# Performance work log

Measured on AMD Instinct MI355X. Metric: run time of the kernel, lower is better.

Reference implementation:

```python
import math
import jax, jax.numpy as jnp
from jax import lax

D_MODEL = 1024
BATCH = 4
SEQ = 8192
DEPTH = 2

GRID_W = 64
CTX_LEN = 256
HEAD_DIM = 64
N_HEADS = D_MODEL // HEAD_DIM
NA_HEADS = N_HEADS // 2
GQA_Q_HEADS = N_HEADS - NA_HEADS
GQA_KV_HEADS = GQA_Q_HEADS // 4
WIN_R = 8
WIN_C = 16
DIFF_HEADS = N_HEADS // 2
DIFF_V_DIM = 2 * HEAD_DIM
D_FF = -(-8 * D_MODEL // (3 * 256)) * 256
Q_BLOCK = 128
ROPE_THETA = 10000.0
EPS = 1e-6
N_MOD = 6

NA_WIDTH = NA_HEADS * HEAD_DIM
GQA_Q_WIDTH = GQA_Q_HEADS * HEAD_DIM
GQA_KV_WIDTH = GQA_KV_HEADS * HEAD_DIM
PAR_IN = 3 * NA_WIDTH + GQA_Q_WIDTH + 2 * GQA_KV_WIDTH
PAR_SPLITS = (NA_WIDTH, 2 * NA_WIDTH, 3 * NA_WIDTH, 3 * NA_WIDTH + GQA_Q_WIDTH,
              3 * NA_WIDTH + GQA_Q_WIDTH + GQA_KV_WIDTH)
PAR_OUT = (NA_HEADS + GQA_Q_HEADS) * HEAD_DIM
DIFF_IN = 3 * DIFF_HEADS * 2 * HEAD_DIM
DIFF_OUT = DIFF_HEADS * DIFF_V_DIM


def rms_norm(x, gain=None):
    xf = x.astype(jnp.float32)
    y = xf * lax.rsqrt(jnp.mean(xf * xf, axis=-1, keepdims=True) + EPS)
    if gain is not None:
        y = y * gain.astype(jnp.float32)
    return y.astype(x.dtype)


def ada_params(cond, w, b):
    m = jax.nn.silu(cond) @ w + b
    return jnp.split(m[..., None, :], N_MOD, axis=-1)


def modulate(h, shift, scale):
    return h * (1.0 + scale) + shift


def axial_angles(n_tokens):
    t = jnp.arange(n_tokens)
    row = (t // GRID_W).astype(jnp.float32)
    col = (t % GRID_W).astype(jnp.float32)
    n_freq = HEAD_DIM // 4
    inv = ROPE_THETA ** (-jnp.arange(n_freq, dtype=jnp.float32) / n_freq)
    ang = jnp.concatenate([row[:, None] * inv, col[:, None] * inv], axis=-1)
    return jnp.cos(ang), jnp.sin(ang)


def apply_rope(x, cos, sin):
    xf = x.astype(jnp.float32).reshape(x.shape[:-1] + (HEAD_DIM // 2, 2))
    x1, x2 = xf[..., 0], xf[..., 1]
    out = jnp.stack([x1 * cos - x2 * sin, x1 * sin + x2 * cos], axis=-1)
    return out.reshape(x.shape).astype(x.dtype)


def to_heads(t, n_heads):
    b, l, _ = t.shape
    return t.reshape(b, l, n_heads, -1).transpose(0, 2, 1, 3)


def merge_heads(o):
    b, h, l, d = o.shape
    return o.transpose(0, 2, 1, 3).reshape(b, l, h * d)


def grouped_attention(q, k, v):
    b, hq, lq, dh = q.shape
    hkv = k.shape[1]
    qg = q.reshape(b, hkv, hq // hkv, lq, dh)
    s = jnp.einsum('bhgqd,bhkd->bhgqk', qg, k).astype(jnp.float32) * (dh ** -0.5)
    p = jax.nn.softmax(s, axis=-1).astype(v.dtype)
    return jnp.einsum('bhgqk,bhkd->bhgqd', p, v).reshape(b, hq, lq, v.shape[-1])


def sweep_queries(attend, *qs):
    b, h, l, _ = qs[0].shape
    nb = l // Q_BLOCK
    blocks = tuple(q.reshape(b, h, nb, Q_BLOCK, q.shape[-1]).transpose(2, 0, 1, 3, 4) for q in qs)
    out = lax.map(lambda blk: attend(*blk), blocks)
    return out.transpose(1, 2, 0, 3, 4).reshape(b, h, l, out.shape[-1])


def neighbourhood_attention(q, k, v, kc, vc, rpb):
    b, h, l, dh = q.shape
    rows = l // GRID_W
    kr = min(WIN_R, rows)
    scale = dh ** -0.5
    qg = q.reshape(b, h, rows, GRID_W, dh)
    kg = k.reshape(b, h, rows, GRID_W, dh)
    vg = v.reshape(b, h, rows, GRID_W, dh)
    cols = jnp.arange(GRID_W)
    col_start = jnp.clip(cols - WIN_C // 2, 0, GRID_W - WIN_C)
    col_idx = col_start[:, None] + jnp.arange(WIN_C)[None, :]
    col_bias = rpb[:, :, col_idx - cols[:, None] + (WIN_C - 1)]
    n_win = kr * WIN_C

    def row_block(r):
        rs = jnp.clip(r - kr // 2, 0, rows - kr)
        q_r = lax.dynamic_index_in_dim(qg, r, axis=2, keepdims=False)
        k_rows = lax.dynamic_slice_in_dim(kg, rs, kr, axis=2)
        v_rows = lax.dynamic_slice_in_dim(vg, rs, kr, axis=2)
        k_win = k_rows[:, :, :, col_idx]
        v_win = v_rows[:, :, :, col_idx]
        row_off = rs + jnp.arange(kr) - r + (WIN_R - 1)
        bias = jnp.take(col_bias, row_off, axis=1).transpose(0, 2, 1, 3)
        s_win = jnp.einsum('bhqd,bhrqjd->bhqrj', q_r, k_win).astype(jnp.float32) * scale + bias[None].astype(jnp.float32)
        s_ctx = jnp.einsum('bhqd,bhkd->bhqk', q_r, kc).astype(jnp.float32) * scale
        p = jax.nn.softmax(jnp.concatenate([s_win.reshape(b, h, GRID_W, n_win), s_ctx], axis=-1), axis=-1)
        p = p.astype(v.dtype)
        p_win = p[..., :n_win].reshape(b, h, GRID_W, kr, WIN_C)
        p_ctx = p[..., n_win:]
        return (jnp.einsum('bhqrj,bhrqjd->bhqd', p_win, v_win)
                + jnp.einsum('bhqk,bhkd->bhqd', p_ctx, vc))

    out = lax.map(row_block, jnp.arange(rows))
    return out.transpose(1, 2, 0, 3, 4).reshape(b, h, l, dh)


def parallel_mixer(h, hc, w_in, w_out, rpb, q_gain, k_gain, cos, sin, need_ctx):
    def split(p):
        nq, nk, nv, gq, gk, gv = jnp.split(p, PAR_SPLITS, axis=-1)
        return (to_heads(nq, NA_HEADS), to_heads(nk, NA_HEADS), to_heads(nv, NA_HEADS),
                rms_norm(to_heads(gq, GQA_Q_HEADS), q_gain), rms_norm(to_heads(gk, GQA_KV_HEADS), k_gain),
                to_heads(gv, GQA_KV_HEADS))
    nq, nk, nv, gq, gk, gv = split(h @ w_in)
    cnq, cnk, cnv, cgq, cgk, cgv = split(hc @ w_in)
    gq = apply_rope(gq, cos, sin)
    gk = apply_rope(gk, cos, sin)
    out_na = neighbourhood_attention(nq, nk, nv, cnk, cnv, rpb)
    k_all = jnp.concatenate([cgk, gk], axis=2)
    v_all = jnp.concatenate([cgv, gv], axis=2)
    out_gqa = sweep_queries(lambda qb: grouped_attention(qb, k_all, v_all), gq)
    y = merge_heads(jnp.concatenate([out_na, out_gqa], axis=1)) @ w_out
    yc = None
    if need_ctx:
        yc_na = grouped_attention(cnq, cnk, cnv)
        yc_g = grouped_attention(cgq, cgk, cgv)
        yc = merge_heads(jnp.concatenate([yc_na, yc_g], axis=1)) @ w_out
    return y, yc


def diff_mixer(h, hc, w_in, w_out, lq1, lk1, lq2, lk2, subln_gain, lambda_init, cos, sin, need_ctx):
    def split(p):
        b, l, _ = p.shape
        q, k, v = jnp.split(p, 3, axis=-1)
        q = q.reshape(b, l, DIFF_HEADS, 2, HEAD_DIM).transpose(0, 2, 3, 1, 4)
        k = k.reshape(b, l, DIFF_HEADS, 2, HEAD_DIM).transpose(0, 2, 3, 1, 4)
        v = v.reshape(b, l, DIFF_HEADS, DIFF_V_DIM).transpose(0, 2, 1, 3)
        return q[:, :, 0], q[:, :, 1], k[:, :, 0], k[:, :, 1], v
    lam = (jnp.exp(jnp.sum(lq1.astype(jnp.float32) * lk1.astype(jnp.float32)))
           - jnp.exp(jnp.sum(lq2.astype(jnp.float32) * lk2.astype(jnp.float32))) + lambda_init)
    scale = HEAD_DIM ** -0.5

    def attend(a1, a2, k1, k2, v):
        s1 = jnp.einsum('bhqd,bhkd->bhqk', a1, k1).astype(jnp.float32) * scale
        s2 = jnp.einsum('bhqd,bhkd->bhqk', a2, k2).astype(jnp.float32) * scale
        p = jax.nn.softmax(s1, axis=-1) - lam * jax.nn.softmax(s2, axis=-1)
        return jnp.einsum('bhqk,bhkd->bhqd', p.astype(v.dtype), v)

    def finish(o):
        return merge_heads(rms_norm(o, subln_gain) * (1.0 - lambda_init)) @ w_out

    q1, q2, k1, k2, v = split(h @ w_in)
    cq1, cq2, ck1, ck2, cv = split(hc @ w_in)
    q1, q2, k1, k2 = (apply_rope(t, cos, sin) for t in (q1, q2, k1, k2))
    k1a = jnp.concatenate([ck1, k1], axis=2)
    k2a = jnp.concatenate([ck2, k2], axis=2)
    va = jnp.concatenate([cv, v], axis=2)
    y = finish(sweep_queries(lambda a1, a2: attend(a1, a2, k1a, k2a, va), q1, q2))
    yc = None
    if need_ctx:
        yc = finish(attend(cq1, cq2, ck1, ck2, cv))
    return y, yc


def swiglu(h, w_gate, w_up, w_down):
    return (jax.nn.silu(h @ w_gate) * (h @ w_up)) @ w_down


def setup_inputs(seed: int = 0) -> dict:
    key = jax.random.key(seed)
    ks = jax.random.split(key, 22)
    n_par = (DEPTH + 1) // 2
    n_diff = DEPTH // 2
    nrm = lambda k, shape: jax.random.normal(k, shape, jnp.float32)
    w = lambda k, shape, fan_in: nrm(k, shape) * fan_in ** -0.5
    gain = lambda k, shape: 1.0 + 0.01 * nrm(k, shape)
    return {
        "x": nrm(ks[0], (BATCH, SEQ, D_MODEL)),
        "c": nrm(ks[1], (BATCH, D_MODEL)),
        "ctx": nrm(ks[2], (BATCH, CTX_LEN, D_MODEL)),
        "c_ctx": nrm(ks[3], (D_MODEL,)),
        "ada_w": 0.5 * w(ks[4], (DEPTH, D_MODEL, N_MOD * D_MODEL), D_MODEL),
        "ada_b": 0.01 * nrm(ks[5], (DEPTH, N_MOD * D_MODEL)),
        "ffn_w_gate": w(ks[6], (DEPTH, D_MODEL, D_FF), D_MODEL),
        "ffn_w_up": w(ks[7], (DEPTH, D_MODEL, D_FF), D_MODEL),
        "ffn_w_down": w(ks[8], (DEPTH, D_FF, D_MODEL), D_FF),
        "par_w_in": w(ks[9], (n_par, D_MODEL, PAR_IN), D_MODEL),
        "par_w_out": w(ks[10], (n_par, PAR_OUT, D_MODEL), PAR_OUT),
        "na_rpb": 0.02 * nrm(ks[11], (n_par, NA_HEADS, 2 * WIN_R - 1, 2 * WIN_C - 1)),
        "gqa_q_gain": gain(ks[12], (n_par, HEAD_DIM)),
        "gqa_k_gain": gain(ks[13], (n_par, HEAD_DIM)),
        "diff_w_in": w(ks[14], (n_diff, D_MODEL, DIFF_IN), D_MODEL),
        "diff_w_out": w(ks[15], (n_diff, DIFF_OUT, D_MODEL), DIFF_OUT),
        "diff_lambda_q1": 0.1 * nrm(ks[16], (n_diff, HEAD_DIM)),
        "diff_lambda_k1": 0.1 * nrm(ks[17], (n_diff, HEAD_DIM)),
        "diff_lambda_q2": 0.1 * nrm(ks[18], (n_diff, HEAD_DIM)),
        "diff_lambda_k2": 0.1 * nrm(ks[19], (n_diff, HEAD_DIM)),
        "diff_subln_gain": gain(ks[20], (n_diff, DIFF_V_DIM)),
        "final_norm_gain": gain(ks[21], (D_MODEL,)),
    }


def reference(x, c, ctx, c_ctx, ada_w, ada_b, ffn_w_gate, ffn_w_up, ffn_w_down,
              par_w_in, par_w_out, na_rpb, gqa_q_gain, gqa_k_gain,
              diff_w_in, diff_w_out, diff_lambda_q1, diff_lambda_k1, diff_lambda_q2, diff_lambda_k2,
              diff_subln_gain, final_norm_gain):
    cos, sin = axial_angles(x.shape[1])
    xc = ctx
    for l in range(DEPTH):
        need_ctx = l < DEPTH - 1
        sh1, sc1, g1, sh2, sc2, g2 = ada_params(c, ada_w[l], ada_b[l])
        csh1, csc1, cg1, csh2, csc2, cg2 = ada_params(c_ctx, ada_w[l], ada_b[l])
        h = modulate(rms_norm(x), sh1, sc1)
        hc = modulate(rms_norm(xc), csh1, csc1)
        i = l // 2
        if l % 2 == 0:
            y, yc = parallel_mixer(h, hc, par_w_in[i], par_w_out[i], na_rpb[i], gqa_q_gain[i], gqa_k_gain[i],
                                   cos, sin, need_ctx)
        else:
            lambda_init = 0.8 - 0.6 * math.exp(-0.3 * l)
            y, yc = diff_mixer(h, hc, diff_w_in[i], diff_w_out[i], diff_lambda_q1[i], diff_lambda_k1[i],
                               diff_lambda_q2[i], diff_lambda_k2[i], diff_subln_gain[i], lambda_init,
                               cos, sin, need_ctx)
        x = x + g1 * y
        x = x + g2 * swiglu(modulate(rms_norm(x), sh2, sc2), ffn_w_gate[l], ffn_w_up[l], ffn_w_down[l])
        if need_ctx:
            xc = xc + cg1 * yc
            xc = xc + cg2 * swiglu(modulate(rms_norm(xc), csh2, csc2), ffn_w_gate[l], ffn_w_up[l], ffn_w_down[l])
    return rms_norm(x, final_norm_gain)
```

## Files before the change

### kernel.hip

```cpp
#include <hip/hip_runtime.h>
#include <hip/hip_cooperative_groups.h>
#include <cstdio>
#include <cstdint>
namespace cg = cooperative_groups;
namespace pg8 {
#define PG8_LAS __attribute__((address_space(3)))
typedef unsigned short bf16_t;
typedef short bf16x8 __attribute__((ext_vector_type(8)));
typedef float f32x4 __attribute__((ext_vector_type(4)));
typedef unsigned u32x4 __attribute__((ext_vector_type(4)));
constexpr int BM = 256, BK = 64, HALF = 128, HTB = HALF * BK * 2  , STAGE_BYTES = 8 * HTB, NXCD = 8, WGM = 8;

__host__ __device__ __forceinline__ int lds_byte(int r, int c) { const int st = (r >> 4) * 2 + (c >> 5), rr = r & 15, cc = c & 31, ob = rr * 64 + cc * 2; return st * 1024 + (ob ^ (((ob >> 9) & 1) << 5)); }
__host__ __device__ __forceinline__ void stage_rc(int b, int& R, int& C) { const int st = b / 1024, sb = b % 1024, swz = sb ^ (((sb >> 9) & 1) << 5); R = (st >> 1) * 16 + swz / 64; C = (st & 1) * 32 + (swz % 64) / 2; }
__host__ __device__ __forceinline__ int perm32(int rho) { const int n = rho >> 4, i = rho & 15; return 8 * (i >> 2) + 4 * n + (i & 3); }

struct Unit { int pm, pn, kc; };
struct Gemm { const bf16_t* A; const bf16_t* Bt; int M, N, K, ld; };

struct StaticOrder {
    static constexpr bool OPAQUE_NT = false;
    int nM, nN, nwg, G, c, skip;
    __host__ __device__ void init(int M, int N, int G_, int c_, int skip_ = 0) { skip = skip_; nM = skip ? 128 : M / BM; nN = N / BM; nwg = nM * nN; G = G_; c = c_; }
    __host__ __device__ bool next(int i, Unit& u) const {
// ... 335 lines not shown
  kf[4]=*(const __attribute__((address_space(3))) bf16x8*)(kp+4096); kf[5]=*(const __attribute__((address_space(3))) bf16x8*)(kp+4608);
  kf[6]=*(const __attribute__((address_space(3))) bf16x8*)(kp+6144); kf[7]=*(const __attribute__((address_space(3))) bf16x8*)(kp+6656);
}
__device__ __forceinline__ void kload2(bf16x8*kf,lds_cptr kp,int j){ kf[2*j]=*(const __attribute__((address_space(3))) bf16x8*)(kp+j*2048); kf[2*j+1]=*(const __attribute__((address_space(3))) bf16x8*)(kp+j*2048+512); }
__device__ __forceinline__ s16x4 vtr(lds_cptr p){ return __builtin_bit_cast(s16x4,__builtin_amdgcn_ds_read_tr16_b64_v4i16((__attribute__((address_space(3))) v4i16_t*)p)); }
__device__ __forceinline__ float rowmax(const f32x16&p0,const f32x16&p1){
  float a=max3f(p0[0],p0[1],p1[0]),b=max3f(p0[2],p0[3],p1[1]);a=max3f(a,p1[2],p1[3]);
  #pragma unroll
  for(int r=4;r<16;r+=4){a=max3f(a,p0[r],p0[r+1]);b=max3f(b,p0[r+2],p0[r+3]);a=max3f(a,p1[r],p1[r+1]);b=max3f(b,p1[r+2],p1[r+3]);}
  const float m=max2f(a,b);
  auto rr=__builtin_amdgcn_permlane32_swap(__float_as_uint(m),__float_as_uint(m),false,false);
  return max2f(__uint_as_float(rr[0]),__uint_as_float(rr[1]));
}
__device__ __forceinline__ void pv(f32x16*o,int vb,bf16x8 pa0,bf16x8 pa1,bf16x8 pa2,bf16x8 pa3){
  #pragma unroll
  for(int d0=0;d0<2;++d0){s16x4 lo[4],hi[4];
    #pragma unroll
    for(int ks=0;ks<4;++ks){
      asm volatile("ds_read_b64_tr_b16 %0,%1 offset:%c2":"=&v"(lo[ks]):"v"(vb),"i"(d0*4096+ks*1024):"memory");
      asm volatile("ds_read_b64_tr_b16 %0,%1 offset:%c2":"=&v"(hi[ks]):"v"(vb),"i"(d0*4096+ks*1024+512):"memory");}
    asm volatile("s_waitcnt lgkmcnt(0)":::"memory");SBAR();
    #define PK(k) (bf16x8){lo[k][0],lo[k][1],lo[k][2],lo[k][3],hi[k][0],hi[k][1],hi[k][2],hi[k][3]}
    o[d0]=__builtin_amdgcn_mfma_f32_32x32x16_bf16(pa0,PK(0),o[d0],0,0,0);
    o[d0]=__builtin_amdgcn_mfma_f32_32x32x16_bf16(pa1,PK(1),o[d0],0,0,0);
    o[d0]=__builtin_amdgcn_mfma_f32_32x32x16_bf16(pa2,PK(2),o[d0],0,0,0);
    o[d0]=__builtin_amdgcn_mfma_f32_32x32x16_bf16(pa3,PK(3),o[d0],0,0,0);
    #undef PK
  }
}

#ifndef ATTN_STORE16
#define ATTN_STORE16(p,v) (*(u32x4*)(p)=(v))
#endif
template<int MODE,int THRL> __device__ __forceinline__ void attn_unit(const bf16*Qw0,int PQ,const bf16*__restrict__ Kh,int PK,const bf16*__restrict__ Vh,int PV,bf16*Ow0,int PO,int NT,int nabase,int nar0,const float*rpbh,char*shm){
  int tid_=threadIdx.x; asm volatile("":"+v"(tid_));
  const int tid=tid_,lane=tid&63,r32=lane&31,hi=lane>>5; const int wid=__builtin_amdgcn_readfirstlane(tid>>6);
  const bf16*Qw=Qw0+(long)wid*QBLK*PQ;
  const unsigned lds0=(unsigned)(uintptr_t)shm;
  float*wsf=(float*)(shm+LDS_WS)+wid*64;
  const bf16*ksrc=Kh+(long)lane*PK+wid*8;
  const bf16*vsrc=Vh+(long)(16*(wid&3)+(lane>>2))*PV+(wid>>2)*32+(lane&3)*8;
  const unsigned kdst=lds0+LDS_K+wid*1024, vdst=lds0+LDS_V+wid*1024;
  #define KROW(t) ((t)*KVBLK+((MODE==1&&(t)>=4)?nabase*64:0))
  #define DMA_K(t,slot) glds16(ksrc+(long)KROW(t)*PK,(unsigned)__builtin_amdgcn_readfirstlane(kdst+(slot)))
  #define DMA_V(t,slot) do{ glds16(vsrc+(long)KROW(t)*PV,(unsigned)__builtin_amdgcn_readfirstlane(vdst+2*(slot))); if(MODE==2)glds16(vsrc+(long)KROW(t)*PV+64,(unsigned)__builtin_amdgcn_readfirstlane(vdst+2*(slot)+SLOTB)); }while(0)
  const int vb0=(int)(lds0+LDS_V)+((lane>>4)&1)*32+(lane&3)*8+(4*hi+((lane&15)>>2))*64;
  const char*Kbase=shm+LDS_K; bf16x8 kf[8];
  const lds_cptr shm3=(lds_cptr)shm; const lds_cptr kp0=shm3+LDS_K+hi*1024+r32*16; const lds_cptr vp0=shm3+LDS_V+((lane>>4)&1)*32+(lane&3)*8+(4*hi+((lane&15)>>2))*64;
  const lds_cfptr tb=(lds_cfptr)(shm3+LDS_TB);
  u32x4_t mf[4];
  const int nar=nar0+(wid>>1), nac=(wid&1)*32+r32;
  DMA_K(0,0);DMA_V(0,0);DMA_K(1,SLOTB);
  bf16x8 qr[4];
  #pragma unroll
  for(int d0=0;d0<4;++d0)qr[d0]=*reinterpret_cast<const bf16x8*>(&Qw[(long)r32*PQ+d0*16+hi*8]);
  float mhat=0.f,l_reg=0.f;constexpr int ND=(MODE==2)?4:2; f32x16 o[4];o[0]=f32x16{};o[1]=f32x16{};o[2]=f32x16{};o[3]=f32x16{};f32x16 negm=f32x16{};asm volatile("":"+v"(negm));
  #define CMASK(P0,P1,t) do{ if(MODE==1&&(t)>=4)na_apply(P0,P1,mf,na_rowok((t),nabase,nar)); }while(0)
  #define MFLOAD(tn) do{ if(MODE==1&&(tn)>=4&&(tn)<NT){ if(na_rowok((tn),nabase,nar))na_mfload(mf,(const unsigned*)rpbh,(tn),nabase,nar,wid&1,lane); } }while(0)
  bool resc=false;
  #define START(P0,P1) do{ const float rm=rowmax(P0,P1); resc=false; \
    { const float dl=rm; mhat=fadd_s(mhat,dl); \
      _Pragma("unroll") for(int r=0;r<16;++r){P0[r]=fsub_s(P0[r],dl);P1[r]=fsub_s(P1[r],dl);} \
      _Pragma("unroll") for(int r=0;r<16;++r)negm[r]=-mhat; asm volatile("":"+v"(negm)); } \
    _Pragma("unroll") for(int r=0;r<16;++r)P0[r]=__builtin_amdgcn_exp2f(P0[r]); }while(0)
  #define RESC() do{ if(resc){ asm volatile("s_waitcnt lgkmcnt(0)":::"memory"); \
      _Pragma("unroll") for(int d_=0;d_<ND;++d_) _Pragma("unroll") for(int r=0;r<16;++r)o[d_][r]*=wsf[crow(r,hi)]; } }while(0)
  f32x16 pA0,pA1,pB0,pB1;
  int sl_prev=0,sl_cur=0,sl_next=SLOTB;
  #define ROT() do{sl_prev=sl_cur;sl_cur=sl_next;sl_next=(sl_next==(NSLOT-1)*SLOTB)?0:sl_next+SLOTB;}while(0)
  DMA_K(2,2*SLOTB);
  if(MODE==2){WAIT_BAR(4);}else{WAIT_BAR(3);}
  qkt(pA0,pA1,Kbase,qr,negm,r32,hi);asm volatile("s_nop 15\n\ts_nop 7":"+v"(pA0),"+v"(pA1));CMASK(pA0,pA1,0);
  START(pA0,pA1);
  _Pragma("unroll") for(int r=0;r<16;++r)pA1[r]=__builtin_amdgcn_exp2f(pA1[r]);
  WAIT_BAR(0);
  DMA_K(3,0);DMA_V(1,SLOTB);
  ROT();
  kload8(kf,kp0+sl_cur);
  if(MODE==2){WAIT_BAR(3);}else{WAIT_BAR(2);}
  s16x4 vlo[8],vhi[8]; u32x4 pw0,pw1,pw2,pw3;
  #define PKW(P,B) cvtpk_s(P[B],P[B+1])
  #define PAF(k) __builtin_bit_cast(bf16x8,pw##k)
  #define VFR(i) (bf16x8){vlo[i][0],vlo[i][1],vlo[i][2],vlo[i][3],vhi[i][0],vhi[i][1],vhi[i][2],vhi[i][3]}
  #define PIN(x) asm volatile("":"+v"(x))
  #define MX3(a,b,c) __builtin_fmaxf(__builtin_fmaxf((a),(b)),(c))
  #define GAPA(MF,A0,A1,A2,A3,W0,W1,PW) do{ MF; sacc+=A0; sacc+=A1; sacc+=A2; sacc+=A3; PIN(sacc); W0; W1; PIN(PW); SBAR(); }while(0)
  #define EX(v) __builtin_amdgcn_exp2f(v)
  #define GAPB(MF,X,B) do{ MF; X[B]=EX(X[B]); X[B+1]=EX(X[B+1]); X[B+2]=EX(X[B+2]); X[B+3]=EX(X[B+3]); PIN(X); SBAR(); }while(0)
  #define GAPB2(MF,X,B) do{ MF; X[B]=EX(X[B]); X[B+1]=EX(X[B+1]); PIN(X); SBAR(); }while(0)
  #define GAPB3(MF,X,A,Y,B,Z,C) do{ MF; X[A]=EX(X[A]); Y[B]=EX(Y[B]); Z[C]=EX(Z[C]); PIN(X); PIN(Z); SBAR(); }while(0)
  #define VRD(i) do{ vlo[i]=vtr(vp_+(((i)>>2)*4096+((i)&3)*1024)); vhi[i]=vtr(vp_+(((i)>>2)*4096+((i)&3)*1024+512)); }while(0)
  #define VRD2(i) do{ if(MODE==2){ vlo[i]=vtr(vp_+(SLOTB+((i)>>2)*4096+((i)&3)*1024)); vhi[i]=vtr(vp_+(SLOTB+((i)>>2)*4096+((i)&3)*1024+512)); SBAR(); } }while(0)
  #define KRD(G,j) do{ if(G){ kload2(kf,kp0+sl_next,j); SBAR(); } }while(0)
  #define STEP(C0,C1,P0,P1,t,GK,GV,GL) do{ SBAR(); \
    const lds_cptr vp_=vp0+2*sl_prev; \
    VRD(0); SBAR(); float sacc=(P0[0]+P0[1]); \
    GAPA(C0=__builtin_amdgcn_mfma_f32_32x32x16_bf16(kf[0],qr[0],negm,0,0,0), P0[2],P0[3],P0[4],P0[5],     pw0[0]=PKW(P0,0), pw0[1]=PKW(P0,2), pw0); \
    VRD(4); SBAR(); GAPA(C1=__builtin_amdgcn_mfma_f32_32x32x16_bf16(kf[1],qr[0],negm,0,0,0), P0[6],P0[7],P0[8],P0[9],     pw0[2]=PKW(P0,4), pw0[3]=PKW(P0,6), pw0); \
    VRD(1); SBAR(); GAPA(C0=__builtin_amdgcn_mfma_f32_32x32x16_bf16(kf[2],qr[1],C0,0,0,0),   P0[10],P0[11],P0[12],P0[13], pw1[0]=PKW(P0,8), pw1[1]=PKW(P0,10), pw1); \
    VRD(5); SBAR(); GAPA(C1=__builtin_amdgcn_mfma_f32_32x32x16_bf16(kf[3],qr[1],C1,0,0,0),   P0[14],P0[15],P1[0],P1[1],   pw1[2]=PKW(P0,12),pw1[3]=PKW(P0,14), pw1); \
    VRD(2); SBAR(); GAPA(C0=__builtin_amdgcn_mfma_f32_32x32x16_bf16(kf[4],qr[2],C0,0,0,0),   P1[2],P1[3],P1[4],P1[5],     pw2[0]=PKW(P1,0), pw2[1]=PKW(P1,2), pw2); \
    VRD(6); SBAR(); GAPA(C1=__builtin_amdgcn_mfma_f32_32x32x16_bf16(kf[5],qr[2],C1,0,0,0),   P1[6],P1[7],P1[8],P1[9],     pw2[2]=PKW(P1,4), pw2[3]=PKW(P1,6), pw2); \
    VRD(3); SBAR(); GAPA(C0=__builtin_amdgcn_mfma_f32_32x32x16_bf16(kf[6],qr[3],C0,0,0,0),   P1[10],P1[11],P1[12],P1[13], pw3[0]=PKW(P1,8), pw3[1]=PKW(P1,10), pw3); \
    VRD(7); SBAR(); GAPA(C1=__builtin_amdgcn_mfma_f32_32x32x16_bf16(kf[7],qr[3],C1,0,0,0),   P1[14],P1[15],0.f,0.f,       pw3[2]=PKW(P1,12),pw3[3]=PKW(P1,14), pw3); \
    l_reg+=sacc; \
    CMASK(C0,C1,t); MFLOAD((t)+1); \
    if(GK){DMA_K((t)+3,sl_cur);} if(GV){DMA_V((t)+1,sl_next);} \
    if(MODE==2){   \
      o[0]=__builtin_amdgcn_mfma_f32_32x32x16_bf16(PAF(0),VFR(0),o[0],0,0,0); VRD2(0); \
      o[1]=__builtin_amdgcn_mfma_f32_32x32x16_bf16(PAF(0),VFR(4),o[1],0,0,0); VRD2(4); \
      o[0]=__builtin_amdgcn_mfma_f32_32x32x16_bf16(PAF(1),VFR(1),o[0],0,0,0); VRD2(1); } \
    { float a=MX3(C0[0],C0[1],C1[0]),b=MX3(C0[2],C0[3],C1[1]); a=MX3(a,C1[2],C1[3]); \
      _Pragma("unroll") for(int r=4;r<16;r+=4){a=MX3(a,C0[r],C0[r+1]);b=MX3(b,C0[r+2],C0[r+3]);a=MX3(a,C1[r],C1[r+1]);b=MX3(b,C1[r+2],C1[r+3]);} \
      float rm=__builtin_fmaxf(a,b); { auto rr=__builtin_amdgcn_permlane32_swap(__float_as_uint(rm),__float_as_uint(rm),false,false); rm=__builtin_fmaxf(__uint_as_float(rr[0]),__uint_as_float(rr[1])); } \
      resc=false; \
      if(__builtin_expect(__any(rm>(float)THRL),0)){ const float dl=__builtin_fmaxf(rm,0.f); mhat+=dl; \
        _Pragma("unroll") for(int r=0;r<16;++r){C0[r]-=dl;C1[r]-=dl;} \
        _Pragma("unroll") for(int r=0;r<16;++r)negm[r]=-mhat; asm volatile("":"+v"(negm)); \
        const float f=__builtin_amdgcn_exp2f(-dl); l_reg*=f; if(hi==0)wsf[r32]=f; resc=true; } } \
    SBAR(); \
    if(MODE!=2){ \
    GAPB(o[0]=__builtin_amdgcn_mfma_f32_32x32x16_bf16(PAF(0),VFR(0),o[0],0,0,0), C0,0); \
    GAPB(o[1]=__builtin_amdgcn_mfma_f32_32x32x16_bf16(PAF(0),VFR(4),o[1],0,0,0), C0,4); \
    KRD(GL,0); GAPB(o[0]=__builtin_amdgcn_mfma_f32_32x32x16_bf16(PAF(1),VFR(1),o[0],0,0,0), C0,8); \
    KRD(GL,1); GAPB(o[1]=__builtin_amdgcn_mfma_f32_32x32x16_bf16(PAF(1),VFR(5),o[1],0,0,0), C0,12); \
    KRD(GL,2); GAPB(o[0]=__builtin_amdgcn_mfma_f32_32x32x16_bf16(PAF(2),VFR(2),o[0],0,0,0), C1,0); \
    KRD(GL,3); GAPB(o[1]=__builtin_amdgcn_mfma_f32_32x32x16_bf16(PAF(2),VFR(6),o[1],0,0,0), C1,4); \
    GAPB(o[0]=__builtin_amdgcn_mfma_f32_32x32x16_bf16(PAF(3),VFR(3),o[0],0,0,0), C1,8); \
    GAPB(o[1]=__builtin_amdgcn_mfma_f32_32x32x16_bf16(PAF(3),VFR(7),o[1],0,0,0), C1,12); \
    } else {   \
    KRD(GL,0); GAPB3(o[1]=__builtin_amdgcn_mfma_f32_32x32x16_bf16(PAF(1),VFR(5),o[1],0,0,0), C0,0,C0,1,C0,2); VRD2(5); \
    KRD(GL,1); GAPB3(o[0]=__builtin_amdgcn_mfma_f32_32x32x16_bf16(PAF(2),VFR(2),o[0],0,0,0), C0,3,C0,4,C0,5); VRD2(2); \
    KRD(GL,2); GAPB3(o[1]=__builtin_amdgcn_mfma_f32_32x32x16_bf16(PAF(2),VFR(6),o[1],0,0,0), C0,6,C0,7,C0,8); VRD2(6); \
    KRD(GL,3); GAPB3(o[0]=__builtin_amdgcn_mfma_f32_32x32x16_bf16(PAF(3),VFR(3),o[0],0,0,0), C0,9,C0,10,C0,11); VRD2(3); \
    GAPB3(o[1]=__builtin_amdgcn_mfma_f32_32x32x16_bf16(PAF(3),VFR(7),o[1],0,0,0), C0,12,C0,13,C0,14); VRD2(7); \
    GAPB3(o[2]=__builtin_amdgcn_mfma_f32_32x32x16_bf16(PAF(0),VFR(0),o[2],0,0,0), C0,15,C1,0,C1,1); \
    GAPB2(o[3]=__builtin_amdgcn_mfma_f32_32x32x16_bf16(PAF(0),VFR(4),o[3],0,0,0), C1,2); \
    GAPB2(o[2]=__builtin_amdgcn_mfma_f32_32x32x16_bf16(PAF(1),VFR(1),o[2],0,0,0), C1,4); \
    GAPB2(o[3]=__builtin_amdgcn_mfma_f32_32x32x16_bf16(PAF(1),VFR(5),o[3],0,0,0), C1,6); \
    GAPB2(o[2]=__builtin_amdgcn_mfma_f32_32x32x16_bf16(PAF(2),VFR(2),o[2],0,0,0), C1,8); \
    GAPB2(o[3]=__builtin_amdgcn_mfma_f32_32x32x16_bf16(PAF(2),VFR(6),o[3],0,0,0), C1,10); \
    GAPB2(o[2]=__builtin_amdgcn_mfma_f32_32x32x16_bf16(PAF(3),VFR(3),o[2],0,0,0), C1,12); \
    GAPB2(o[3]=__builtin_amdgcn_mfma_f32_32x32x16_bf16(PAF(3),VFR(7),o[3],0,0,0), C1,14); \
    } \
    }while(0)
  int t=1;
  for(;t+5<NT;t+=2){
    STEP(pB0,pB1,pA0,pA1,t,true,true,true);     if(MODE==2){WAIT_BAR(3);}else{WAIT_BAR(2);} RESC(); ROT();
    STEP(pA0,pA1,pB0,pB1,t+1,true,true,true);   if(MODE==2){WAIT_BAR(3);}else{WAIT_BAR(2);} RESC(); ROT();
  }
  #define CMASK_DUP(P0,P1,t) do{ if(MODE==1&&(t)>=4)namask(P0,P1,(t),nabase,nar,nac,hi,tb); }while(0)
  #define ENDW(tt) do{ if((tt)+3<NT){ if(MODE==2){WAIT_BAR(3);}else{WAIT_BAR(2);} } else if((tt)+2<NT){ if(MODE==2){WAIT_BAR(2);}else{WAIT_BAR(1);} } else {WAIT_BAR(0);} }while(0)
  for(;t+1<NT;t+=2){
    STEP(pB0,pB1,pA0,pA1,t,(t+3<NT),(t+1<NT),(t+1<NT));       ENDW(t);   RESC(); ROT();
    STEP(pA0,pA1,pB0,pB1,t+1,(t+4<NT),(t+2<NT),(t+2<NT));     ENDW(t+1); RESC(); ROT();
  }
  STEP(pB0,pB1,pA0,pA1,NT-1,false,false,false); RESC();
  { float sacc=pB0[0]+pB0[1]; _Pragma("unroll") for(int r=2;r<16;++r)sacc+=pB0[r]; _Pragma("unroll") for(int r=0;r<16;++r)sacc+=pB1[r]; l_reg+=sacc;
    pw0=(u32x4){PKW(pB0,0),PKW(pB0,2),PKW(pB0,4),PKW(pB0,6)};pw1=(u32x4){PKW(pB0,8),PKW(pB0,10),PKW(pB0,12),PKW(pB0,14)};pw2=(u32x4){PKW(pB1,0),PKW(pB1,2),PKW(pB1,4),PKW(pB1,6)};pw3=(u32x4){PKW(pB1,8),PKW(pB1,10),PKW(pB1,12),PKW(pB1,14)};
    SBAR(); pv(o,vb0+2*sl_cur,PAF(0),PAF(1),PAF(2),PAF(3)); if(MODE==2){ SBAR(); pv(o+2,vb0+2*sl_cur+SLOTB,PAF(0),PAF(1),PAF(2),PAF(3)); } }
  #undef PKW
  #undef PAF
  #undef VFR
  #undef PIN
  #undef MX3
  #undef GAPA
  #undef GAPB
  #undef GAPB2
  #undef GAPB3
  #undef EX
  #undef VRD
  #undef VRD2
  #undef KRD
  #undef STEP
  #undef ENDW
  {auto rr=__builtin_amdgcn_permlane32_swap(__float_as_uint(l_reg),__float_as_uint(l_reg),false,false);l_reg=__uint_as_float(rr[0])+__uint_as_float(rr[1]);}
  if(hi==0)wsf[32+r32]=l_reg;asm volatile("s_waitcnt lgkmcnt(0)":::"memory");
  float rli[16];
  #pragma unroll
  for(int r=0;r<16;++r)rli[r]=__builtin_amdgcn_rcpf(wsf[32+crow(r,hi)]);
  bf16*Ow=Ow0+(long)wid*QBLK*PO;
  { bf16*stg=(bf16*)(shm+LDS_OST)+wid*2048;
    #pragma unroll
    for(int hf=0;hf<ND/2;++hf){
    #pragma unroll
    for(int r=0;r<16;++r){const int orow=crow(r,hi);
      #pragma unroll
      for(int d0=0;d0<2;++d0)stg[orow*64+d0*32+r32]=__float2bfloat16(o[2*hf+d0][r]*rli[r]);}
    asm volatile("s_waitcnt lgkmcnt(0)":::"memory");
    #pragma unroll
    for(int i=0;i<4;++i){const int row=i*8+(lane>>3),ch=lane&7; const u32x4 v=*(const u32x4*)(stg+row*64+ch*8); ATTN_STORE16(Ow+(long)row*PO+hf*64+ch*8,v);}
    asm volatile("s_waitcnt lgkmcnt(0)":::"memory"); } }
  asm volatile("s_waitcnt lgkmcnt(0)\n\ts_barrier":::"memory");
  #undef DMA_K
  #undef DMA_V
  #undef KROW
  #undef CMASK_DUP
  #undef CMASK
  #undef MFLOAD
  #undef START
  #undef RESC
  #undef ROT
}
constexpr int ATTN_LDS_BYTES=LDS_BYTES;
#undef SBAR
#undef WAIT_BAR
}
constexpr int DMODEL = 1024, NBATCH = 4, SEQ = 8192, CTXL = 256, TPB = SEQ + CTXL  , MROWS = NBATCH * TPB  , DFF = 2816;
constexpr int PAR_IN = 2304, DIFF_IN = 3072, NMOD6 = 6 * DMODEL;
constexpr float EPS = 1e-6f;
constexpr float LAMBDA_INIT = 0.35550906759096925f;
constexpr int NWAVES = 8, NTHREADS = NWAVES * 64;
constexpr size_t WS_W_IN0 = 0;
constexpr size_t WS_W_OUT0 = WS_W_IN0 + (size_t)PAR_IN * DMODEL * 2;
constexpr size_t WS_W_GU0 = WS_W_OUT0 + (size_t)DMODEL * DMODEL * 2;
constexpr size_t WS_W_DN0 = WS_W_GU0 + (size_t)2 * DFF * DMODEL * 2;
constexpr size_t WS_W_IN1 = WS_W_DN0 + (size_t)DMODEL * DFF * 2;
constexpr size_t WS_W_OUT1 = WS_W_IN1 + (size_t)DIFF_IN * DMODEL * 2;
constexpr size_t WS_W_GU1 = WS_W_OUT1 + (size_t)DMODEL * DMODEL * 2;
constexpr size_t WS_W_DN1 = WS_W_GU1 + (size_t)2 * DFF * DMODEL * 2;
constexpr size_t WS_MOD = WS_W_DN1 + (size_t)DMODEL * DFF * 2;
constexpr size_t WS_ROPE = WS_MOD + (size_t)2 * 5 * NMOD6 * 4;
constexpr size_t WS_X = WS_ROPE + (size_t)128 * 16 * 2 * 4;
constexpr size_t WS_XN = WS_X + (size_t)MROWS * DMODEL * 4;
constexpr size_t WS_QKV = WS_XN + (size_t)MROWS * DMODEL * 2;
constexpr size_t WS_END = WS_QKV + (size_t)MROWS * DIFF_IN * 2;
constexpr size_t WS_PART = WS_END + 65536;
static_assert(WS_PART + (size_t)11 * 1024 * 1024 * 4 <= (size_t)512 * 1024 * 1024, "d_ws map");
constexpr size_t WS_MF = WS_PART + (size_t)11 * 1024 * 1024 * 4;
// ... 172 lines not shown
            if constexpr (l == 0) {
                pg8::Gemm g{XN, W_IN(0), MROWS, PAR_IN, DMODEL, DMODEL}; pg8::StaticOrder S; S.init(MROWS, PAR_IN, G, bx);
                pg8::EpiBf16<0> E{QKV, PAR_IN, nullptr, 512, 512, attn_body::C2};
                pg8::gemm_phase<pg8::EpiBf16<0>, pg8::StaticOrder, PG8_ALIGN, PG8_SP2>(ldsl, g, S, E);
            } else {
                pg8::Gemm g{XN, W_IN(1), MROWS, DIFF_IN, DMODEL, DMODEL}; pg8::StaticOrder S; S.init(MROWS, DIFF_IN, G, bx);
                pg8::EpiQKVRope E{QKV, DIFF_IN, ROPE, attn_body::C2};
                pg8::gemm_phase<pg8::EpiQKVRope, pg8::StaticOrder, PG8_ALIGN, PG8_SP2>(ldsl, g, S, E);
            }
        }
        xcd_barrier(bar);
        if constexpr (l == 0) {
            const int lane = FRESH_LANE();
            for (int row = gw; row < MROWS; row += NGW) {
                const int b = row / TPB, t = row - b * TPB; const bool islat = t >= CTXL; const int pos = t - CTXL;
                unsigned* rp = (unsigned*)(QKV + (size_t)row * PAR_IN + 1536);
#pragma unroll
                for (int j = 0; j < 5; ++j) { const int p = lane + 64 * j, head = p >> 5, i = p & 31; const unsigned w = rp[p];
                    float x1 = bflo(w), x2 = bfhi(w); float ss = x1 * x1 + x2 * x2;
#pragma unroll
                    for (int o = 1; o < 32; o <<= 1) ss += __shfl_xor(ss, o);
                    const float rstd = 1.0f / sqrtf(ss * (1.0f / 64.0f) + EPS); const float* gn = head < 8 ? a.q_gain : a.k_gain;
                    x1 = x1 * rstd * gn[2 * i]; x2 = x2 * rstd * gn[2 * i + 1];
                    if (islat) { const int pp = (i < 16) ? (pos >> 6) : (pos & 63); const float cs = ROPE[(pp * 16 + (i & 15)) * 2], sn = ROPE[(pp * 16 + (i & 15)) * 2 + 1];
                        const float y1 = x1 * cs - x2 * sn, y2 = x1 * sn + x2 * cs; x1 = y1; x2 = y2; }
                    if (head < 8) { x1 *= attn_body::C2; x2 *= attn_body::C2; }
                    rp[p] = pk2(x1, x2); }
            }
            xcd_barrier(bar);
        }
        {
            typedef attn_body::bf16 abf; abf* qkv = (abf*)QKV;
            if constexpr (l == 0) {
                const int pern = (1024 + G - 1) / G;
                for (int i = 0; i < pern; ++i) { const int n = vcu * pern + i; if (n >= 1024) break;
                    const int b = n >> 8, h = (n >> 5) & 7, qb = n & 31; const int r0 = qb * 4; int nb = r0 - 4; nb = nb < 0 ? 0 : (nb > 116 ? 116 : nb);
                    const size_t rb = (size_t)b * TPB, rq = rb + CTXL + (size_t)qb * 256;
                    attn_body::attn_unit<1, 8>(qkv + rq * PAR_IN + h * 64, PAR_IN, qkv + rb * PAR_IN + 512 + h * 64, PAR_IN, qkv + rb * PAR_IN + 1024 + h * 64, PAR_IN,
                                               (abf*)AO + rq * DMODEL + h * 64, DMODEL, 16, nb, r0, (const float*)(ws + WS_MF) + (size_t)h * (15 * 2 * 64 * 16), (char*)lds); }
            }
            if constexpr (l == 0) {
                const int nun = 1024 + 64; const int per = (nun + G - 1) / G;
                for (int i = 0; i < per; ++i) {
                    AttnDesc d; bool ok = true;
                    int g; if (i < 4) g = vcu * 4 + i; else { g = 1024 + vcu; if (vcu >= 64) ok = false; }
                    if (G != 256) { g = i * G + vcu; ok = g < nun; }
                    if (ok && g < 1024) { const int bk = g >> 7, b = bk >> 1, kvh = bk & 1, rem = g & 127, head = kvh * 4 + (rem >> 5), qb = rem & 31;
                        const size_t rb = (size_t)b * TPB, rq = rb + CTXL + (size_t)qb * 256;
                        d.Q = qkv + rq * PAR_IN + 1536 + head * 64; d.K = qkv + rb * PAR_IN + 2048 + kvh * 64; d.V = qkv + rb * PAR_IN + 2176 + kvh * 64; d.O = (abf*)AO + rq * DMODEL + 512 + head * 64;
                        d.PQ = d.PK = d.PV = PAR_IN; d.PO = DMODEL; d.NT = TPB / 64; }
                    else if (ok) { const int u = g - 1024, b = u >> 4, hd = u & 15; const size_t rb = (size_t)b * TPB;
                        if (hd < 8) { d.Q = qkv + rb * PAR_IN + hd * 64; d.K = qkv + rb * PAR_IN + 512 + hd * 64; d.V = qkv + rb * PAR_IN + 1024 + hd * 64; }
                        else { const int gh = hd - 8; d.Q = qkv + rb * PAR_IN + 1536 + gh * 64; d.K = qkv + rb * PAR_IN + 2048 + (gh >> 2) * 64; d.V = qkv + rb * PAR_IN + 2176 + (gh >> 2) * 64; }
                        d.O = (abf*)AO + rb * DMODEL + hd * 64; d.PQ = d.PK = d.PV = PAR_IN; d.PO = DMODEL; d.NT = CTXL / 64; }
                    if (ok) attn_body::attn_unit<0, 8>(d.Q, d.PQ, d.K, d.PK, d.V, d.PV, d.O, d.PO, d.NT, 0, 0, nullptr, (char*)lds);
                }
            } else {
                const int nun = 2048; const int per = (nun + G - 1) / G;
                const float lam = expf(wave_sum(a.lq1[FRESH_LANE()] * a.lk1[FRESH_LANE()])) - expf(wave_sum(a.lq2[FRESH_LANE()] * a.lk2[FRESH_LANE()])) + LAMBDA_INIT;
                for (int i = 0; i < per; ++i) {
                    int g; bool ok = true; if (G == 256) g = (((vcu >> 5) * 4 + (i >> 1)) << 6) + (i & 1) * 32 + (vcu & 31); else { g = i * G + vcu; ok = g < nun; }
                    if (ok) { const int bh = g >> 6, b = bh >> 3, h = bh & 7, sub = g & 63, map = sub >> 5, qb = sub & 31;
                        const size_t rb = (size_t)b * TPB, rq = rb + CTXL + (size_t)qb * 256;
                        attn_body::attn_unit<2, 8>(qkv + rq * DIFF_IN + h * 128 + map * 64, DIFF_IN, qkv + rb * DIFF_IN + 1024 + h * 128 + map * 64, DIFF_IN, qkv + rb * DIFF_IN + 2048 + h * 128, DIFF_IN,
                                                   (abf*)OP + ((size_t)b * SEQ + (size_t)qb * 256) * 2048 + map * 1024 + h * 128, 2048, TPB / 64, 0, 0, nullptr, (char*)lds);
                        if (G == 256 && map == 1) {
                            asm volatile("s_waitcnt vmcnt(0)" ::: "memory"); __builtin_amdgcn_fence(__ATOMIC_SEQ_CST, "workgroup");
                            const int lane = FRESH_LANE(), rsub = lane >> 3, ch = lane & 7;
                            const f32x4* gp = (const f32x4*)(a.subln + ch * 16); const f32x4 g0 = gp[0], g1 = gp[1], g2 = gp[2], g3 = gp[3];
                            const float gn[16] = {g0.x, g0.y, g0.z, g0.w, g1.x, g1.y, g1.z, g1.w, g2.x, g2.y, g2.z, g2.w, g3.x, g3.y, g3.z, g3.w};
#pragma unroll
                            for (int it = 0; it < 4; ++it) { const int r = wave * 32 + it * 8 + rsub; const size_t lr = (size_t)b * SEQ + (size_t)qb * 256 + r;
                                const v4u* p1 = (const v4u*)(OP + lr * 2048 + h * 128) + ch * 2; const v4u* p2 = (const v4u*)(OP + lr * 2048 + 1024 + h * 128) + ch * 2;
                                const v4u a0 = p1[0], a1 = p1[1], b0 = p2[0], b1 = p2[1];
                                const unsigned wa[8] = {a0.x, a0.y, a0.z, a0.w, a1.x, a1.y, a1.z, a1.w}, wb[8] = {b0.x, b0.y, b0.z, b0.w, b1.x, b1.y, b1.z, b1.w};
                                float o[16]; float ss = 0.f;
#pragma unroll
                                for (int e = 0; e < 8; ++e) { o[2 * e] = bflo(wa[e]) - lam * bflo(wb[e]); o[2 * e + 1] = bfhi(wa[e]) - lam * bfhi(wb[e]); ss += o[2 * e] * o[2 * e] + o[2 * e + 1] * o[2 * e + 1]; }
                                ss += __shfl_xor(ss, 1); ss += __shfl_xor(ss, 2); ss += __shfl_xor(ss, 4);
                                const float rs = (1.0f - LAMBDA_INIT) / sqrtf(ss * (1.0f / 128.0f) + EPS);
                                unsigned w[8];
#pragma unroll
                                for (int e = 0; e < 8; ++e) w[e] = pk2(o[2 * e] * rs * gn[2 * e], o[2 * e + 1] * rs * gn[2 * e + 1]);
                                v4u* op = (v4u*)(AO + (rq + r) * DMODEL + h * 128) + ch * 2; op[0] = (v4u){w[0], w[1], w[2], w[3]}; op[1] = (v4u){w[4], w[5], w[6], w[7]}; }
                        }
                    }
                }
            }
        }
        xcd_barrier(bar);
        if (l == 1 && G != 256) {
            const int lane = FRESH_LANE();
            const float d1 = wave_sum(a.lq1[lane] * a.lk1[lane]), d2 = wave_sum(a.lq2[lane] * a.lk2[lane]);
            const float lam = expf(d1) - expf(d2) + LAMBDA_INIT;
            const f32x4* gp = (const f32x4*)(a.subln + (lane & 7) * 16); const f32x4 g0 = gp[0], g1 = gp[1], g2 = gp[2], g3 = gp[3];
            const float gn[16] = {g0.x, g0.y, g0.z, g0.w, g1.x, g1.y, g1.z, g1.w, g2.x, g2.y, g2.z, g2.w, g3.x, g3.y, g3.z, g3.w};
            for (int lr = gw; lr < NBATCH * SEQ; lr += NGW) {
                const int b = lr / SEQ, pos = lr - b * SEQ; const size_t row = (size_t)b * TPB + CTXL + pos;
// ... 164 lines not shown
```

Measured before the change: 4.559 ms.

## Prefetch next attention unit's first K/V tiles during current unit's last step

Attention units processed back-to-back by a workgroup now carry LDS ring-slot rotation state across calls. During the final step of each unit, the first K and V tiles of the next unit are issued as DMA into the free slots, so the next unit skips its prologue loads and waits on fewer outstanding transfers. This targets the pipeline fill bubble at each unit boundary. It adds address-delta bookkeeping in all three attention loops and a risk of slot or sync mistakes, for example in the diff-attention epilogue that follows a prefetch.

```diff
diff --git a/kernel.hip b/kernel.hip
--- a/kernel.hip
+++ b/kernel.hip
@@ -391,7 +391,8 @@
 #ifndef ATTN_STORE16
 #define ATTN_STORE16(p,v) (*(u32x4*)(p)=(v))
 #endif
-template<int MODE,int THRL> __device__ __forceinline__ void attn_unit(const bf16*Qw0,int PQ,const bf16*__restrict__ Kh,int PK,const bf16*__restrict__ Vh,int PV,bf16*Ow0,int PO,int NT,int nabase,int nar0,const float*rpbh,char*shm){
+template<int MODE,int THRL> __device__ __forceinline__ void attn_unit(const bf16*Qw0,int PQ,const bf16*__restrict__ Kh,int PK,const bf16*__restrict__ Vh,int PV,bf16*Ow0,int PO,int NT,int nabase,int nar0,const float*rpbh,char*shm,int&rot,bool pre,bool hasn,long dKn,long dVn){
+  #define NXT(x) (((x)==(NSLOT-1)*SLOTB)?0:(x)+SLOTB)
   int tid_=threadIdx.x; asm volatile("":"+v"(tid_));
   const int tid=tid_,lane=tid&63,r32=lane&31,hi=lane>>5; const int wid=__builtin_amdgcn_readfirstlane(tid>>6);
   const bf16*Qw=Qw0+(long)wid*QBLK*PQ;
@@ -409,7 +410,7 @@
   const lds_cfptr tb=(lds_cfptr)(shm3+LDS_TB);
   u32x4_t mf[4];
   const int nar=nar0+(wid>>1), nac=(wid&1)*32+r32;
-  DMA_K(0,0);DMA_V(0,0);DMA_K(1,SLOTB);
+  if(!pre){ DMA_K(0,rot);DMA_V(0,rot);DMA_K(1,NXT(rot)); }
   bf16x8 qr[4];
   #pragma unroll
   for(int d0=0;d0<4;++d0)qr[d0]=*reinterpret_cast<const bf16x8*>(&Qw[(long)r32*PQ+d0*16+hi*8]);
@@ -425,15 +426,16 @@
   #define RESC() do{ if(resc){ asm volatile("s_waitcnt lgkmcnt(0)":::"memory"); \
       _Pragma("unroll") for(int d_=0;d_<ND;++d_) _Pragma("unroll") for(int r=0;r<16;++r)o[d_][r]*=wsf[crow(r,hi)]; } }while(0)
   f32x16 pA0,pA1,pB0,pB1;
-  int sl_prev=0,sl_cur=0,sl_next=SLOTB;
+  int sl_prev=rot,sl_cur=rot,sl_next=NXT(rot);
+  bool pfnow=false;
   #define ROT() do{sl_prev=sl_cur;sl_cur=sl_next;sl_next=(sl_next==(NSLOT-1)*SLOTB)?0:sl_next+SLOTB;}while(0)
-  DMA_K(2,2*SLOTB);
-  if(MODE==2){WAIT_BAR(4);}else{WAIT_BAR(3);}
-  qkt(pA0,pA1,Kbase,qr,negm,r32,hi);asm volatile("s_nop 15\n\ts_nop 7":"+v"(pA0),"+v"(pA1));CMASK(pA0,pA1,0);
+  if(!pre){ DMA_K(2,NXT(sl_next)); }
+  if(pre){WAIT_BAR(0);}else if(MODE==2){WAIT_BAR(4);}else{WAIT_BAR(3);}
+  qkt(pA0,pA1,Kbase+sl_cur,qr,negm,r32,hi);asm volatile("s_nop 15\n\ts_nop 7":"+v"(pA0),"+v"(pA1));CMASK(pA0,pA1,0);
   START(pA0,pA1);
   _Pragma("unroll") for(int r=0;r<16;++r)pA1[r]=__builtin_amdgcn_exp2f(pA1[r]);
   WAIT_BAR(0);
-  DMA_K(3,0);DMA_V(1,SLOTB);
+  DMA_K(3,sl_cur);DMA_V(1,sl_next);
   ROT();
   kload8(kf,kp0+sl_cur);
   if(MODE==2){WAIT_BAR(3);}else{WAIT_BAR(2);}
@@ -465,6 +467,12 @@
     l_reg+=sacc; \
     CMASK(C0,C1,t); MFLOAD((t)+1); \
     if(GK){DMA_K((t)+3,sl_cur);} if(GV){DMA_V((t)+1,sl_next);} \
+    if(pfnow){   \
+      const bf16*ksn=ksrc+dKn; const bf16*vsn=vsrc+dVn; \
+      glds16(ksn,(unsigned)__builtin_amdgcn_readfirstlane(kdst+sl_next)); \
+      glds16(vsn,(unsigned)__builtin_amdgcn_readfirstlane(vdst+2*sl_next)); if(MODE==2)glds16(vsn+64,(unsigned)__builtin_amdgcn_readfirstlane(vdst+2*sl_next+SLOTB)); \
+      glds16(ksn+(long)KVBLK*PK,(unsigned)__builtin_amdgcn_readfirstlane(kdst+sl_prev)); \
+      glds16(ksn+(long)2*KVBLK*PK,(unsigned)__builtin_amdgcn_readfirstlane(kdst+sl_cur)); } \
     if(MODE==2){   \
       o[0]=__builtin_amdgcn_mfma_f32_32x32x16_bf16(PAF(0),VFR(0),o[0],0,0,0); VRD2(0); \
       o[1]=__builtin_amdgcn_mfma_f32_32x32x16_bf16(PAF(0),VFR(4),o[1],0,0,0); VRD2(4); \
@@ -514,7 +522,7 @@
     STEP(pB0,pB1,pA0,pA1,t,(t+3<NT),(t+1<NT),(t+1<NT));       ENDW(t);   RESC(); ROT();
     STEP(pA0,pA1,pB0,pB1,t+1,(t+4<NT),(t+2<NT),(t+2<NT));     ENDW(t+1); RESC(); ROT();
   }
-  STEP(pB0,pB1,pA0,pA1,NT-1,false,false,false); RESC();
+  pfnow=hasn; STEP(pB0,pB1,pA0,pA1,NT-1,false,false,false); RESC(); pfnow=false;
   { float sacc=pB0[0]+pB0[1]; _Pragma("unroll") for(int r=2;r<16;++r)sacc+=pB0[r]; _Pragma("unroll") for(int r=0;r<16;++r)sacc+=pB1[r]; l_reg+=sacc;
     pw0=(u32x4){PKW(pB0,0),PKW(pB0,2),PKW(pB0,4),PKW(pB0,6)};pw1=(u32x4){PKW(pB0,8),PKW(pB0,10),PKW(pB0,12),PKW(pB0,14)};pw2=(u32x4){PKW(pB1,0),PKW(pB1,2),PKW(pB1,4),PKW(pB1,6)};pw3=(u32x4){PKW(pB1,8),PKW(pB1,10),PKW(pB1,12),PKW(pB1,14)};
     SBAR(); pv(o,vb0+2*sl_cur,PAF(0),PAF(1),PAF(2),PAF(3)); if(MODE==2){ SBAR(); pv(o+2,vb0+2*sl_cur+SLOTB,PAF(0),PAF(1),PAF(2),PAF(3)); } }
@@ -550,10 +558,12 @@
     #pragma unroll
     for(int i=0;i<4;++i){const int row=i*8+(lane>>3),ch=lane&7; const u32x4 v=*(const u32x4*)(stg+row*64+ch*8); ATTN_STORE16(Ow+(long)row*PO+hf*64+ch*8,v);}
     asm volatile("s_waitcnt lgkmcnt(0)":::"memory"); } }
+  rot=sl_next;
   asm volatile("s_waitcnt lgkmcnt(0)\n\ts_barrier":::"memory");
   #undef DMA_K
   #undef DMA_V
   #undef KROW
+  #undef NXT
   #undef CMASK_DUP
   #undef CMASK
   #undef MFLOAD
@@ -792,38 +802,53 @@
         {
             typedef attn_body::bf16 abf; abf* qkv = (abf*)QKV;
             if constexpr (l == 0) {
-                const int pern = (1024 + G - 1) / G;
+                const int pern = (1024 + G - 1) / G; int rot = 0; bool pre = false;
                 for (int i = 0; i < pern; ++i) { const int n = vcu * pern + i; if (n >= 1024) break;
                     const int b = n >> 8, h = (n >> 5) & 7, qb = n & 31; const int r0 = qb * 4; int nb = r0 - 4; nb = nb < 0 ? 0 : (nb > 116 ? 116 : nb);
                     const size_t rb = (size_t)b * TPB, rq = rb + CTXL + (size_t)qb * 256;
+                    const int n2 = n + 1; const bool hasn = (i + 1 < pern) && (n2 < 1024); const int b2 = n2 >> 8, h2 = (n2 >> 5) & 7; const size_t rb2 = (size_t)b2 * TPB;
                     attn_body::attn_unit<1, 8>(qkv + rq * PAR_IN + h * 64, PAR_IN, qkv + rb * PAR_IN + 512 + h * 64, PAR_IN, qkv + rb * PAR_IN + 1024 + h * 64, PAR_IN,
-                                               (abf*)AO + rq * DMODEL + h * 64, DMODEL, 16, nb, r0, (const float*)(ws + WS_MF) + (size_t)h * (15 * 2 * 64 * 16), (char*)lds); }
+                                               (abf*)AO + rq * DMODEL + h * 64, DMODEL, 16, nb, r0, (const float*)(ws + WS_MF) + (size_t)h * (15 * 2 * 64 * 16), (char*)lds,
+                                               rot, pre, hasn, (long)((rb2 * PAR_IN + h2 * 64) - (rb * PAR_IN + h * 64)), (long)((rb2 * PAR_IN + h2 * 64) - (rb * PAR_IN + h * 64)));
+                    pre = hasn; }
             }
             if constexpr (l == 0) {
-                const int nun = 1024 + 64; const int per = (nun + G - 1) / G;
+                const int nun = 1024 + 64; const int per = (nun + G - 1) / G; int rot = 0; bool pre = false;
+#define L0_UNIT_G(i_, g_, ok_) do { ok_ = true; if ((i_) < 4) g_ = vcu * 4 + (i_); else { g_ = 1024 + vcu; if (vcu >= 64) ok_ = false; } if (G != 256) { g_ = (i_) * G + vcu; ok_ = g_ < nun; } if ((i_) >= per) ok_ = false; } while (0)
+#define L0_UNIT_DESC(d_, g_) do { if (g_ < 1024) { const int bk = g_ >> 7, b = bk >> 1, kvh = bk & 1, rem = g_ & 127, head = kvh * 4 + (rem >> 5), qb = rem & 31; \
+                        const size_t rb = (size_t)b * TPB, rq = rb + CTXL + (size_t)qb * 256; \
+                        d_.Q = qkv + rq * PAR_IN + 1536 + head * 64; d_.K = qkv + rb * PAR_IN + 2048 + kvh * 64; d_.V = qkv + rb * PAR_IN + 2176 + kvh * 64; d_.O = (abf*)AO + rq * DMODEL + 512 + head * 64; \
+                        d_.PQ = d_.PK = d_.PV = PAR_IN; d_.PO = DMODEL; d_.NT = TPB / 64; } \
+                    else { const int u = g_ - 1024, b = u >> 4, hd = u & 15; const size_t rb = (size_t)b * TPB; \
+                        if (hd < 8) { d_.Q = qkv + rb * PAR_IN + hd * 64; d_.K = qkv + rb * PAR_IN + 512 + hd * 64; d_.V = qkv + rb * PAR_IN + 1024 + hd * 64; } \
+                        else { const int gh = hd - 8; d_.Q = qkv + rb * PAR_IN + 1536 + gh * 64; d_.K = qkv + rb * PAR_IN + 2048 + (gh >> 2) * 64; d_.V = qkv + rb * PAR_IN + 2176 + (gh >> 2) * 64; } \
+                        d_.O = (abf*)AO + rb * DMODEL + hd * 64; d_.PQ = d_.PK = d_.PV = PAR_IN; d_.PO = DMODEL; d_.NT = CTXL / 64; } } while (0)
                 for (int i = 0; i < per; ++i) {
-                    AttnDesc d; bool ok = true;
-                    int g; if (i < 4) g = vcu * 4 + i; else { g = 1024 + vcu; if (vcu >= 64) ok = false; }
-                    if (G != 256) { g = i * G + vcu; ok = g < nun; }
-                    if (ok && g < 1024) { const int bk = g >> 7, b = bk >> 1, kvh = bk & 1, rem = g & 127, head = kvh * 4 + (rem >> 5), qb = rem & 31;
-                        const size_t rb = (size_t)b * TPB, rq = rb + CTXL + (size_t)qb * 256;
-                        d.Q = qkv + rq * PAR_IN + 1536 + head * 64; d.K = qkv + rb * PAR_IN + 2048 + kvh * 64; d.V = qkv + rb * PAR_IN + 2176 + kvh * 64; d.O = (abf*)AO + rq * DMODEL + 512 + head * 64;
-                        d.PQ = d.PK = d.PV = PAR_IN; d.PO = DMODEL; d.NT = TPB / 64; }
-                    else if (ok) { const int u = g - 1024, b = u >> 4, hd = u & 15; const size_t rb = (size_t)b * TPB;
-                        if (hd < 8) { d.Q = qkv + rb * PAR_IN + hd * 64; d.K = qkv + rb * PAR_IN + 512 + hd * 64; d.V = qkv + rb * PAR_IN + 1024 + hd * 64; }
-                        else { const int gh = hd - 8; d.Q = qkv + rb * PAR_IN + 1536 + gh * 64; d.K = qkv + rb * PAR_IN + 2048 + (gh >> 2) * 64; d.V = qkv + rb * PAR_IN + 2176 + (gh >> 2) * 64; }
-                        d.O = (abf*)AO + rb * DMODEL + hd * 64; d.PQ = d.PK = d.PV = PAR_IN; d.PO = DMODEL; d.NT = CTXL / 64; }
-                    if (ok) attn_body::attn_unit<0, 8>(d.Q, d.PQ, d.K, d.PK, d.V, d.PV, d.O, d.PO, d.NT, 0, 0, nullptr, (char*)lds);
+                    AttnDesc d, d2; bool ok, ok2; int g, g2;
+                    L0_UNIT_G(i, g, ok); L0_UNIT_G(i + 1, g2, ok2);
+                    if (!ok) { pre = false; continue; }
+                    L0_UNIT_DESC(d, g); d2 = d; if (ok2) L0_UNIT_DESC(d2, g2);
+                    attn_body::attn_unit<0, 8>(d.Q, d.PQ, d.K, d.PK, d.V, d.PV, d.O, d.PO, d.NT, 0, 0, nullptr, (char*)lds, rot, pre, ok2, (long)(d2.K - d.K), (long)(d2.V - d.V));
+                    pre = ok2;
                 }
+#undef L0_UNIT_G
+#undef L0_UNIT_DESC
             } else {
                 const int nun = 2048; const int per = (nun + G - 1) / G;
                 const float lam = expf(wave_sum(a.lq1[FRESH_LANE()] * a.lk1[FRESH_LANE()])) - expf(wave_sum(a.lq2[FRESH_LANE()] * a.lk2[FRESH_LANE()])) + LAMBDA_INIT;
+                int rot = 0; bool pre = false;
                 for (int i = 0; i < per; ++i) {
                     int g; bool ok = true; if (G == 256) g = (((vcu >> 5) * 4 + (i >> 1)) << 6) + (i & 1) * 32 + (vcu & 31); else { g = i * G + vcu; ok = g < nun; }
+                    int g2; bool ok2 = (i + 1 < per); if (G == 256) g2 = (((vcu >> 5) * 4 + ((i + 1) >> 1)) << 6) + ((i + 1) & 1) * 32 + (vcu & 31); else { g2 = (i + 1) * G + vcu; ok2 = ok2 && g2 < nun; }
+                    if (!ok2) g2 = g;
+                    const int bh2 = g2 >> 6, b2 = bh2 >> 3, h2 = bh2 & 7, map2 = (g2 & 63) >> 5; const size_t rb2 = (size_t)b2 * TPB;
+                    if (!ok) pre = false;
                     if (ok) { const int bh = g >> 6, b = bh >> 3, h = bh & 7, sub = g & 63, map = sub >> 5, qb = sub & 31;
                         const size_t rb = (size_t)b * TPB, rq = rb + CTXL + (size_t)qb * 256;
                         attn_body::attn_unit<2, 8>(qkv + rq * DIFF_IN + h * 128 + map * 64, DIFF_IN, qkv + rb * DIFF_IN + 1024 + h * 128 + map * 64, DIFF_IN, qkv + rb * DIFF_IN + 2048 + h * 128, DIFF_IN,
-                                                   (abf*)OP + ((size_t)b * SEQ + (size_t)qb * 256) * 2048 + map * 1024 + h * 128, 2048, TPB / 64, 0, 0, nullptr, (char*)lds);
+                                                   (abf*)OP + ((size_t)b * SEQ + (size_t)qb * 256) * 2048 + map * 1024 + h * 128, 2048, TPB / 64, 0, 0, nullptr, (char*)lds,
+                                                   rot, pre, ok2, (long)(rb2 * DIFF_IN + h2 * 128 + map2 * 64) - (long)(rb * DIFF_IN + h * 128 + map * 64), (long)(rb2 * DIFF_IN + h2 * 128) - (long)(rb * DIFF_IN + h * 128));
+                        pre = ok2;
                         if (G == 256 && map == 1) {
                             asm volatile("s_waitcnt vmcnt(0)" ::: "memory"); __builtin_amdgcn_fence(__ATOMIC_SEQ_CST, "workgroup");
                             const int lane = FRESH_LANE(), rsub = lane >> 3, ch = lane & 7;
```

After: 4.535 ms (median of 3 runs). About the same (-0.5%).
